# Performance work log

Measured on AMD Instinct MI355X. Metric: run time of the kernel, lower is better.

The kernel has to match this reference:

```python
"""Hybrid decoder trunk: DEPTH post-norm (DeepNorm) layers, each with three sub-layers.

  1. hybrid token mixer: ONE combined input projection whose columns are split
     among three parallel head groups (all reading the same post-normalised stream):
       A  short gated convolution   (4 channel groups, D_MODEL/4 channels)
       B  chunked causal gMLP        (4 head groups,   D_MODEL/4 channels)
       C  differential attention     (4 heads,         D_MODEL/2 channels)
     outputs concatenated over head groups -> ONE output projection.
  2. cross-attention (4 heads) into 256 memory tokens.
  3. dense SwiGLU FFN.
  Each sub-layer: x <- LayerNorm(alpha * x + sublayer(x)).
  T5 relative-position bias table (32 buckets) shared by all layers, added to
  the logits of both softmax maps of every differential-attention head.

Inputs:  x (BATCH, SEQ, D_MODEL), mem (BATCH, 256, D_MODEL), per-layer weights
         stacked along a leading DEPTH axis.
Output:  (BATCH, SEQ, D_MODEL)
"""
import math
import jax, jax.numpy as jnp
from jax import lax

D_MODEL = 2048
BATCH = 2
SEQ = 8192
DEPTH = 2

N_MEM = 256
MEM_HEADS = 4
MEM_HEAD_DIM = D_MODEL // MEM_HEADS
CONV_WIDTH = D_MODEL // 4
CONV_K = 3
GMLP_WIDTH = D_MODEL // 4
GMLP_GROUPS = 4
GMLP_GROUP_DIM = GMLP_WIDTH // GMLP_GROUPS
CHUNK = 128
DIFF_HEAD_DIM = 128
DIFF_WIDTH = D_MODEL // 2
DIFF_HEADS = DIFF_WIDTH // (2 * DIFF_HEAD_DIM)
Q_BLOCK = 128
MIX_WIDTH = CONV_WIDTH + GMLP_WIDTH + DIFF_WIDTH
SPLITS = (CONV_WIDTH, 2 * CONV_WIDTH, 3 * CONV_WIDTH,
          3 * CONV_WIDTH + GMLP_WIDTH, 3 * CONV_WIDTH + 2 * GMLP_WIDTH,
          3 * CONV_WIDTH + 2 * GMLP_WIDTH + DIFF_WIDTH,
          3 * CONV_WIDTH + 2 * GMLP_WIDTH + 2 * DIFF_WIDTH)
IN_COLS = 3 * CONV_WIDTH + 2 * GMLP_WIDTH + 3 * DIFF_WIDTH
NUM_BUCKETS = 32
MAX_DISTANCE = 128
BIAS_HEADS = 2 * DIFF_HEADS
D_FF = -(-8 * D_MODEL // (3 * 256)) * 256
ALPHA = (2 * DEPTH) ** 0.25
BETA = (8 * DEPTH) ** -0.25
LN_EPS = 1e-5


def layer_norm(x, g, b):
    xf = x.astype(jnp.float32)
    mu = jnp.mean(xf, axis=-1, keepdims=True)
    var = jnp.mean(jnp.square(xf - mu), axis=-1, keepdims=True)
    return ((xf - mu) * lax.rsqrt(var + LN_EPS) * g + b).astype(x.dtype)


def rms_norm(x, g):
    xf = x.astype(jnp.float32)
    return xf * lax.rsqrt(jnp.mean(xf * xf, axis=-1, keepdims=True) + LN_EPS) * g


def causal_bucket(n):
    max_exact = NUM_BUCKETS // 2
    nf = jnp.maximum(n, 1).astype(jnp.float32)
    large = max_exact + (jnp.log(nf / max_exact) / math.log(MAX_DISTANCE / max_exact)
                         * (NUM_BUCKETS - max_exact)).astype(jnp.int32)
    large = jnp.minimum(large, NUM_BUCKETS - 1)
    return jnp.where(n < max_exact, n, large)


def short_conv_mixer(b_gate, c_gate, h, conv_w):
    z = c_gate * h
    y = lax.conv_general_dilated(
        z, conv_w[:, None, :].astype(z.dtype), window_strides=(1,),
        padding=[(CONV_K - 1, 0)], dimension_numbers=('NWC', 'WIO', 'NWC'),
        feature_group_count=CONV_WIDTH)
    return b_gate * y


def chunk_gmlp_mixer(u, v, ln_g, ln_b, w_s, b_s):
    bsz, seq, _ = v.shape
    u = jax.nn.gelu(u)
    v = layer_norm(jax.nn.gelu(v), ln_g, ln_b)
    vc = v.reshape(bsz, seq // CHUNK, CHUNK, GMLP_GROUPS, GMLP_GROUP_DIM)
    causal = jnp.tril(jnp.ones((CHUNK, CHUNK), dtype=bool))
    ws = jnp.where(causal, w_s, jnp.zeros_like(w_s))
    sv = jnp.einsum('gts,bnsgc->bntgc', ws, vc) + jnp.transpose(b_s)[None, None, :, :, None]
    return u * sv.reshape(bsz, seq, GMLP_WIDTH)


def diff_attention(q, k, v, lam, lam_init, subln_g, bias_by_dist):
    bsz, seq = q.shape[0], q.shape[1]
    nb = seq // Q_BLOCK
    scale = DIFF_HEAD_DIM ** -0.5
    qb = jnp.moveaxis(q.reshape(bsz, nb, Q_BLOCK, DIFF_HEADS, 2, DIFF_HEAD_DIM), 1, 0)
    k_pos = jnp.arange(seq)

    def block(args):
        q_blk, i = args
        q_pos = i * Q_BLOCK + jnp.arange(Q_BLOCK)
        dist = q_pos[:, None] - k_pos[None, :]
        bias = jnp.transpose(bias_by_dist[jnp.maximum(dist, 0)], (2, 3, 0, 1))
        logits = jnp.einsum('bqhmd,bkhmd->bhmqk', q_blk, k).astype(jnp.float32) * scale + bias
        logits = jnp.where(dist >= 0, logits, -jnp.inf)
        p = jax.nn.softmax(logits, axis=-1)
        a = p[:, :, 0] - lam * p[:, :, 1]
        return jnp.einsum('bhqk,bkhe->bqhe', a, v)

    out = lax.map(block, (qb, jnp.arange(nb)))
    out = jnp.moveaxis(out, 0, 1).reshape(bsz, seq, DIFF_HEADS, 2 * DIFF_HEAD_DIM)
    out = rms_norm(out, subln_g) * (1.0 - lam_init)
    return out.reshape(bsz, seq, DIFF_WIDTH).astype(v.dtype)


def hybrid_mixer(x, lam_init, bias_by_dist, w_in, conv_w, gmlp_ln_g, gmlp_ln_b,
                 gmlp_ws, gmlp_bs, lambda_q, lambda_k, subln_g, w_out):
    bsz, seq, _ = x.shape
    proj = x @ w_in
    b_gate, c_gate, h, u, v, q, k, va = jnp.split(proj, SPLITS, axis=-1)
    y_a = short_conv_mixer(b_gate, c_gate, h, conv_w)
    y_b = chunk_gmlp_mixer(u, v, gmlp_ln_g, gmlp_ln_b, gmlp_ws, gmlp_bs)
    lq = lambda_q.astype(jnp.float32)
    lk = lambda_k.astype(jnp.float32)
    lam = jnp.exp(jnp.sum(lq[0] * lk[0])) - jnp.exp(jnp.sum(lq[1] * lk[1])) + lam_init
    y_c = diff_attention(q.reshape(bsz, seq, DIFF_HEADS, 2, DIFF_HEAD_DIM),
                         k.reshape(bsz, seq, DIFF_HEADS, 2, DIFF_HEAD_DIM),
                         va.reshape(bsz, seq, DIFF_HEADS, 2 * DIFF_HEAD_DIM),
                         lam, lam_init, subln_g, bias_by_dist)
    y = jnp.concatenate([y_a, y_b.astype(y_a.dtype), y_c.astype(y_a.dtype)], axis=-1)
    return y @ w_out


def memory_attention(x, mem, w_q, w_kv, w_o):
    bsz, seq, _ = x.shape
    n_mem = mem.shape[1]
    q = (x @ w_q).reshape(bsz, seq, MEM_HEADS, MEM_HEAD_DIM)
    kv = (mem @ w_kv).reshape(bsz, n_mem, 2, MEM_HEADS, MEM_HEAD_DIM)
    k, v = kv[:, :, 0], kv[:, :, 1]
    logits = jnp.einsum('bshd,bmhd->bhsm', q, k).astype(jnp.float32) * MEM_HEAD_DIM ** -0.5
    p = jax.nn.softmax(logits, axis=-1).astype(x.dtype)
    o = jnp.einsum('bhsm,bmhd->bshd', p, v).reshape(bsz, seq, MEM_HEADS * MEM_HEAD_DIM)
    return o @ w_o


def swiglu(x, w_gu, w_down):
    g, u = jnp.split(x @ w_gu, 2, axis=-1)
    return (jax.nn.silu(g) * u) @ w_down


def setup_inputs(seed: int = 0) -> dict:
    key = jax.random.key(seed)
    ks = jax.random.split(key, 32)
    f32 = jnp.float32

    def nrm(k, shape, scale):
        return jax.random.normal(k, shape, f32) * scale

    def gain(k, shape):
        return 1.0 + 0.02 * jax.random.normal(k, shape, f32)

    L = DEPTH
    return {
        "x": nrm(ks[0], (BATCH, SEQ, D_MODEL), 1.0),
        "mem": nrm(ks[1], (BATCH, N_MEM, D_MODEL), 1.0),
        "rel_bias": nrm(ks[2], (NUM_BUCKETS, BIAS_HEADS), 0.5),
        "w_in": nrm(ks[3], (L, D_MODEL, IN_COLS), D_MODEL ** -0.5),
        "conv_w": nrm(ks[4], (L, CONV_K, CONV_WIDTH), CONV_K ** -0.5),
        "gmlp_ln_g": gain(ks[5], (L, GMLP_WIDTH)),
        "gmlp_ln_b": nrm(ks[6], (L, GMLP_WIDTH), 0.02),
        "gmlp_ws": nrm(ks[7], (L, GMLP_GROUPS, CHUNK, CHUNK), CHUNK ** -0.5),
        "gmlp_bs": 1.0 + nrm(ks[8], (L, GMLP_GROUPS, CHUNK), 0.05),
        "diff_lambda_q": nrm(ks[9], (L, 2, DIFF_HEAD_DIM), 0.1),
        "diff_lambda_k": nrm(ks[10], (L, 2, DIFF_HEAD_DIM), 0.1),
        "diff_subln_g": gain(ks[11], (L, 2 * DIFF_HEAD_DIM)),
        "w_mix_out": nrm(ks[12], (L, MIX_WIDTH, D_MODEL), BETA * MIX_WIDTH ** -0.5),
        "ln_mix_g": gain(ks[13], (L, D_MODEL)),
        "ln_mix_b": nrm(ks[14], (L, D_MODEL), 0.02),
        "w_mem_q": nrm(ks[15], (L, D_MODEL, D_MODEL), D_MODEL ** -0.5),
        "w_mem_kv": nrm(ks[16], (L, D_MODEL, 2 * D_MODEL), D_MODEL ** -0.5),
        "w_mem_out": nrm(ks[17], (L, D_MODEL, D_MODEL), BETA * D_MODEL ** -0.5),
        "ln_mem_g": gain(ks[18], (L, D_MODEL)),
        "ln_mem_b": nrm(ks[19], (L, D_MODEL), 0.02),
        "w_ffn_gu": nrm(ks[20], (L, D_MODEL, 2 * D_FF), D_MODEL ** -0.5),
        "w_ffn_down": nrm(ks[21], (L, D_FF, D_MODEL), BETA * D_FF ** -0.5),
        "ln_ffn_g": gain(ks[22], (L, D_MODEL)),
        "ln_ffn_b": nrm(ks[23], (L, D_MODEL), 0.02),
    }


def reference(x, mem, rel_bias, w_in, conv_w, gmlp_ln_g, gmlp_ln_b, gmlp_ws, gmlp_bs,
              diff_lambda_q, diff_lambda_k, diff_subln_g, w_mix_out, ln_mix_g, ln_mix_b,
              w_mem_q, w_mem_kv, w_mem_out, ln_mem_g, ln_mem_b,
              w_ffn_gu, w_ffn_down, ln_ffn_g, ln_ffn_b):
    seq = x.shape[1]
    bias_by_dist = rel_bias.astype(jnp.float32)[causal_bucket(jnp.arange(seq))]
    bias_by_dist = bias_by_dist.reshape(seq, DIFF_HEADS, 2)
    for l in range(DEPTH):
        lam_init = 0.8 - 0.6 * math.exp(-0.3 * l)
        mix = hybrid_mixer(x, lam_init, bias_by_dist, w_in[l], conv_w[l], gmlp_ln_g[l],
                           gmlp_ln_b[l], gmlp_ws[l], gmlp_bs[l], diff_lambda_q[l],
                           diff_lambda_k[l], diff_subln_g[l], w_mix_out[l])
        x = layer_norm(ALPHA * x + mix, ln_mix_g[l], ln_mix_b[l])
        x = layer_norm(ALPHA * x + memory_attention(x, mem, w_mem_q[l], w_mem_kv[l], w_mem_out[l]),
                       ln_mem_g[l], ln_mem_b[l])
        x = layer_norm(ALPHA * x + swiglu(x, w_ffn_gu[l], w_ffn_down[l]),
                       ln_ffn_g[l], ln_ffn_b[l])
    return x
```

## Files before the change

kernel.hip:

```cpp
#include <hip/hip_runtime.h>
#include <hip/hip_cooperative_groups.h>
#include <hip/hip_bf16.h>
#include <cstdio>
#include <cstdint>
namespace cg = cooperative_groups;

constexpr int BATCH = 2, SEQ = 8192, DM = 2048, DEPTH = 2, T = BATCH * SEQ;
constexpr int NMEM = 256, INC = 5632, DFF = 5632;
constexpr float ALPHA = 1.4142135623730951f;
constexpr float LN_EPS = 1e-5f;
constexpr int NTHR = 512, NWAVES = 8;

constexpr size_t MiB = 1u << 20;
constexpr size_t WS_LAM = 0;
constexpr size_t WS_BTAB = 4096;
constexpr size_t WS_BAR = 512 * 1024;
constexpr size_t WS_C = 576 * 1024;
constexpr int C_Q = 0, C_GU = 4096, C_IN = 4096 + 22528, C_QK2 = 4096 + 22528 + 11264, C_LAYER = C_QK2 + 2048;
constexpr size_t WS_ST = 12 * MiB;
constexpr size_t WS_WTRIL = 1 * MiB;
constexpr size_t WS_MEMBF = 2 * MiB;
constexpr size_t WS_KV = 4 * MiB;
constexpr size_t WS_W = 16 * MiB;
constexpr size_t W_IN = 0, W_OUT = 22 * MiB, W_Q = 30 * MiB, W_KV = 38 * MiB, W_O = 54 * MiB, W_GU = 62 * MiB, W_D = 106 * MiB, W_LAYER = 128 * MiB;
// ... 419 lines not shown
#define VMW() asm volatile("s_waitcnt vmcnt(0)" ::: "memory")
#define VMWN(n) asm volatile("s_waitcnt vmcnt(%0)" :: "i"(n) : "memory")
#define SLOAD_H(Kp, Vp, k0) do { S.st_v0 = load8(ROW(Vp, k0, sr)); S.st_v1 = load8(ROW(Vp, k0, 32 + sr));              \
                         S.st_k0 = load8(ROW(Kp, k0, sr)); S.st_k1 = load8(ROW(Kp, k0, 32 + sr)); } while (0)
#define SWRITE_HK(bf) do { *(bf16x8*)(K_lds + (bf) * SHM_K + kws) = S.st_k0; *(bf16x8*)(K_lds + (bf) * SHM_K + kws + 32 * 256) = S.st_k1; } while (0)
#define SWRITE_HV(bf) do { *(bf16x8*)(V_lds + (bf) * SHM_V + vst0) = S.st_v0; *(bf16x8*)(V_lds + (bf) * SHM_V + vst1) = S.st_v1; } while (0)
#define SWRITE_H(bf) do { SWRITE_HV(bf); SWRITE_HK(bf); } while (0)
__device__ __forceinline__ void attn_prime(const BlockRef& cur, char* lds, Seam& S) {
    const int tid = ltid(), wid = __builtin_amdgcn_readfirstlane(tid >> 6), lane = tid & 63, r32 = lane & 31, hi = lane >> 5;
    const int sr = tid >> 4, sc = (tid & 15) * 8, kws = KSWZ(sr, sc * 2); char* K_lds = lds + 2 * SHM_V;
    const int kb0 = 0;
    for (int d0 = 0; d0 < 8; ++d0) S.qr[d0] = load8(cur.Q + (size_t)(wid * QBLK + r32) * D + d0 * 16 + hi * 8);
    SLOAD_H(cur.K, cur.V, kb0); VMW(); SWRITE_HK(0);
    __syncthreads();
}
__device__ __forceinline__ void attn_block(const BlockRef& cur, const BlockRef& nxt, char* lds, Seam& S) {
    const int tid = ltid(), wid = __builtin_amdgcn_readfirstlane(tid >> 6), lane = tid & 63, r32 = lane & 31, hi = lane >> 5;
    const int j_lo = 0;
    const int j_hi = (cur.P0 + QB - 1) / KVBLK + 1;
    const int NT = j_hi - j_lo;
    const int kbn = 0;
    const int qlo = cur.P0 + wid * QBLK, qm = qlo + r32 - 4 * hi;
    char* V_lds = lds; char* K_lds = lds + 2 * SHM_V;
    float* ws = (float*)(lds + 2 * SHM_V + 2 * SHM_K) + wid * 64; float* li_l = ws, * al_l = ws + 32;
    const float* bt = (const float*)(lds + BT_OFF) + cur.hm * 256;
    float m_reg = -1e30f, l_reg = 0; f32x16 o[4] = {};
    const int sr = tid >> 4, sc = (tid & 15) * 8, vst0 = v_st(sr, sc), vst1 = v_st(32 + sr, sc), kws = KSWZ(sr, sc * 2);
    const int vb0 = (int)(uintptr_t)V_lds + v_rd_base(lane);
    const bf16* Kh = cur.K; const bf16* Vh = cur.V;
#define RESC(a) do { if (__any((a) < 1.f)) { if (hi == 0) al_l[r32] = (a); asm volatile("s_waitcnt lgkmcnt(0)" ::: "memory");              \
                     for (int d_ = 0; d_ < 4; ++d_) for (int r = 0; r < 16; ++r) o[d_][r] *= al_l[crow(r, hi)]; } } while (0)
#define KBASE(t) ((j_lo + (t)) * KVBLK)
#define MASKT(P0_, P1_, t) do { const int kb_ = KBASE(t); if (kb_ + KVBLK - 1 > qlo - 128) bias_mask_tile(P0_, P1_, qm - kb_, bt); } while (0)
    constexpr int NQL = 8;
#define SEAM_K0() do { VMWN(NQL); SWRITE_HK(0); SBAR(); } while (0)
    f32x16 pA0, pA1, pB0, pB1; float mnA, mnB, alA, alB; bf16x8 pa0, pa1, pa2, pa3;
    SWRITE_HV(0); SBAR();
    if (NT > 1) { SLOAD_H(Kh, Vh, KBASE(1)); }
    SBAR(); qkt<0>(pA0, pA1, K_lds, r32, hi, S.qr);
    MASKT(pA0, pA1, 0); partialSM(pA0, pA1, m_reg, mnA, alA);
    if (NT > 1) { VMW(); SWRITE_H(1); }
    __syncthreads();
#define HALF_STEP(PX0, PX1, mnX, alX, PY0, PY1, alY, t, KB, VB, SB) do {                                                      \
        SBAR(); qkt<KB>(PX0, PX1, K_lds, r32, hi, S.qr);                                             \
        finishSM(PY0, PY1, alY, l_reg, pa0, pa1, pa2, pa3); SBAR();                                                           \
        if ((t) + 1 < NT) { SLOAD_H(Kh, Vh, KBASE((t) + 1)); SBAR(); }                                               \
        pv_tile<VB>(o, vb0, pa0, pa1, pa2, pa3); MASKT(PX0, PX1, (t)); partialSM(PX0, PX1, m_reg, mnX, alX);                                        \
        __syncthreads();                                                                                                      \
        if ((t) + 1 < NT) { VMW(); SWRITE_H(SB); }                                                                          \
        RESC(alX); __syncthreads(); } while (0)
    for (int t = 1; t + 1 < NT; t += 2) {
        HALF_STEP(pB0, pB1, mnB, alB, pA0, pA1, alA, t, 1, 0, 0);
        HALF_STEP(pA0, pA1, mnA, alA, pB0, pB1, alB, t + 1, 0, 1, 1);
    }
    const bool even = (NT & 1) == 0;
    if (even) { SBAR(); qkt<1>(pB0, pB1, K_lds, r32, hi, S.qr); SBAR(); }
    SLOAD_H(nxt.K, nxt.V, kbn); SBAR();
#pragma unroll
    for (int d0 = 0; d0 < 8; ++d0) S.qr[d0] = load8(nxt.Q + (size_t)(wid * QBLK + r32) * D + d0 * 16 + hi * 8);
    SBAR();
    finishSM(pA0, pA1, alA, l_reg, pa0, pa1, pa2, pa3); SBAR();
    pv_tile<0>(o, vb0, pa0, pa1, pa2, pa3);
    if (even) { MASKT(pB0, pB1, NT - 1); partialSM(pB0, pB1, m_reg, mnB, alB); __syncthreads(); RESC(alB);
        finishSM(pB0, pB1, alB, l_reg, pa0, pa1, pa2, pa3); SBAR(); pv_tile<1>(o, vb0, pa0, pa1, pa2, pa3); }
    SBAR(); SEAM_K0();
    if (hi == 0) li_l[r32] = l_reg; asm volatile("s_waitcnt lgkmcnt(0)" ::: "memory");
    float rli[16];
#pragma unroll
    for (int r = 0; r < 16; ++r) rli[r] = __builtin_amdgcn_rcpf(li_l[crow(r, hi)]);
    float* Ow = cur.O + (size_t)(wid * QBLK) * D;
#pragma unroll
    for (int r = 0; r < 16; ++r) { const int orow = crow(r, hi);
#pragma unroll
        for (int d0 = 0; d0 < 4; ++d0) { const float v = o[d0][r] * rli[r]; Ow[(size_t)orow * D + d0 * 32 + r32] = v; } }
    __syncthreads();
#undef RESC
#undef KBASE
#undef MASKT
#undef SEAM_K0
#undef HALF_STEP
}
#undef ROW
#undef VMW
#undef VMWN
#undef SLOAD_H
#undef SWRITE_HK
#undef SWRITE_HV
#undef SWRITE_H
}

namespace att2 {
using att::bf16; using att::D; using att::SHM_K; using att::SHM_V;
constexpr int L_V = 0, L_K = 65536, L_P = 98304, L_AL = 131072, L_FL = 132096, L_LB = 132224, L_BT = 133120;
struct Blk { const bf16* Q; const bf16* K; const bf16* V0; const bf16* V1; float* O0; float* O1; int P0; int hm; };
__device__ __forceinline__ void qkt_rt(f32x16& p0, f32x16& p1, const char* Kb, int r32, int hi, const bf16x8* qr) {
    p0 = f32x16{}; p1 = f32x16{};
    const char* kb[4];
#pragma unroll
    for (int dd = 0; dd < 4; ++dd) kb[dd] = Kb + KSWZ(r32, (dd * 16 + hi * 8) * 2);
#pragma unroll
    for (int d0 = 0; d0 < 8; ++d0) { const char* a = kb[d0 & 3] + (d0 >> 2) * 128;
        bf16x8 b0 = *reinterpret_cast<const bf16x8*>(a);
        bf16x8 b1 = *reinterpret_cast<const bf16x8*>(a + 32 * 256);
        p0 = __builtin_amdgcn_mfma_f32_32x32x16_bf16(b0, qr[d0], p0, 0, 0, 0);
        p1 = __builtin_amdgcn_mfma_f32_32x32x16_bf16(b1, qr[d0], p1, 0, 0, 0); }
}
#define A2_LOADT(t) do { const size_t ro_ = (size_t)((t) * 64 + sr) * D + sc; \
        sk0 = att::load8(c.K + ro_); sk1 = att::load8(c.K + ro_ + 32 * D); sv00 = att::load8(c.V0 + ro_); sv01 = att::load8(c.V0 + ro_ + 32 * D); sv10 = att::load8(c.V1 + ro_); sv11 = att::load8(c.V1 + ro_ + 32 * D); } while (0)
#define A2_WRITET(buf) do { char* kd_ = lds + L_K + (buf) * SHM_K; char* vd_ = lds + L_V + (buf) * 2 * SHM_V; \
        *(bf16x8*)(kd_ + kws) = sk0; *(bf16x8*)(kd_ + kws + 32 * 256) = sk1; *(bf16x8*)(vd_ + vst0) = sv00; *(bf16x8*)(vd_ + vst1) = sv01; *(bf16x8*)(vd_ + SHM_V + vst0) = sv10; *(bf16x8*)(vd_ + SHM_V + vst1) = sv11; } while (0)
__device__ __forceinline__ void attn2_block(const Blk& c, char* lds) {
    const int tid = ltid(), wid = __builtin_amdgcn_readfirstlane(tid >> 6), lane = tid & 63, r32 = lane & 31, hi = lane >> 5;
    const int g = wid & 3;
    const int NT = (c.P0 + 127) / 64 + 1;
    const int sr = tid >> 4, sc = (tid & 15) * 8, kws = KSWZ(sr, sc * 2), vst0 = att::v_st(sr, sc), vst1 = att::v_st(32 + sr, sc);
    bf16x8 sk0, sk1, sv00, sv01, sv10, sv11;
    float* ALb = (float*)(lds + L_AL) + g * 64; unsigned* FLb = (unsigned*)(lds + L_FL) + g * 2; float* LBb = (float*)(lds + L_LB) + g * 32;
    char* Pb = lds + L_P + g * 8192;
    A2_LOADT(0);
    if (wid < 4) {
        bf16x8 qr[8];
#pragma unroll
        for (int d0 = 0; d0 < 8; ++d0) qr[d0] = att::load8(c.Q + (size_t)(g * 32 + r32) * D + d0 * 16 + hi * 8);
        asm volatile("s_waitcnt vmcnt(0)" ::: "memory"); A2_WRITET(0); __syncthreads();
        const int qlo = c.P0 + g * 32, qm = qlo + r32 - 4 * hi;
        const float* bt = (const float*)(lds + L_BT) + c.hm * 256;
        float m_reg = -1e30f, l_reg = 0.f;
        for (int s = 0; s <= NT; ++s) {
            const int par = s & 1;
            if (s + 1 < NT) A2_LOADT(s + 1);
            SBAR();
            if (s < NT) {
                f32x16 p0, p1; float mn, al; bf16x8 pa0, pa1, pa2, pa3;
                qkt_rt(p0, p1, lds + L_K + par * SHM_K, r32, hi, qr);
                const int kb_ = s * 64;
                if (kb_ + 63 > qlo - 128) att::bias_mask_tile(p0, p1, qm - kb_, bt);
                att::partialSM(p0, p1, m_reg, mn, al);
                att::finishSM(p0, p1, al, l_reg, pa0, pa1, pa2, pa3);
                char* pw = Pb + par * 4096 + lane * 16;
                *(bf16x8*)(pw) = pa0; *(bf16x8*)(pw + 1024) = pa1; *(bf16x8*)(pw + 2048) = pa2; *(bf16x8*)(pw + 3072) = pa3;
                if (hi == 0) ALb[par * 32 + r32] = al;
                const bool resc = __any(al < 1.f);
                if (lane == 0) FLb[par] = resc ? 1u : 0u;
            }
            __syncthreads();
            if (s + 1 < NT) { asm volatile("s_waitcnt vmcnt(0)" ::: "memory"); A2_WRITET((s + 1) & 1); }
            __syncthreads();
        }
        if (hi == 0) LBb[r32] = l_reg;
        __syncthreads();
        __syncthreads();
    } else {
        asm volatile("s_waitcnt vmcnt(0)" ::: "memory"); A2_WRITET(0); __syncthreads();
        typedef att::s16x4 s16x4;
        f32x16 o[8];
#pragma unroll
        for (int d_ = 0; d_ < 8; ++d_) o[d_] = f32x16{};
        const int vbase = (int)(uintptr_t)(lds + L_V) + att::v_rd_base(lane) + (g >> 1) * SHM_V + (g & 1) * 1024;
        const float* ALall = (const float*)(lds + L_AL); const unsigned* FLall = (const unsigned*)(lds + L_FL); const char* Pall = lds + L_P;
        for (int s = 0; s <= NT; ++s) {
            if (s + 1 < NT) A2_LOADT(s + 1);
            SBAR();
            if (s >= 1) {
                const int par = (s - 1) & 1;
                const int vb = vbase + par * 2 * SHM_V;
                s16x4 vl[2][4], vh[2][4];
#define TRRD(dst, off) asm volatile("ds_read_b64_tr_b16 %0, %1 offset:%2" : "=&v"(dst) : "v"(vb), "i"(off) : "memory")
#define TRQ(dq) do { TRRD(vl[dq][0], (dq) * 512); TRRD(vh[dq][0], (dq) * 512 + 2048); TRRD(vl[dq][1], (dq) * 512 + 4096); TRRD(vh[dq][1], (dq) * 512 + 6144); \
                     TRRD(vl[dq][2], (dq) * 512 + 8192); TRRD(vh[dq][2], (dq) * 512 + 10240); TRRD(vl[dq][3], (dq) * 512 + 12288); TRRD(vh[dq][3], (dq) * 512 + 14336); } while (0)
                TRQ(0); TRQ(1);
#undef TRQ
#undef TRRD
#pragma unroll
                for (int rg = 0; rg < 4; ++rg) {
                    const unsigned fl = (unsigned)__builtin_amdgcn_readfirstlane((int)FLall[rg * 2 + par]);
                    if (fl) {
#pragma unroll
                        for (int r = 0; r < 16; ++r) { const float a_ = ALall[rg * 64 + par * 32 + att::crow(r, hi)]; o[rg * 2][r] *= a_; o[rg * 2 + 1][r] *= a_; } }
                    const char* pr = Pall + rg * 8192 + par * 4096 + lane * 16;
                    const bf16x8 pa0 = *(const bf16x8*)(pr), pa1 = *(const bf16x8*)(pr + 1024), pa2 = *(const bf16x8*)(pr + 2048), pa3 = *(const bf16x8*)(pr + 3072);
                    asm volatile("s_waitcnt lgkmcnt(0)" ::: "memory"); SBAR();
#pragma unroll
                    for (int dq = 0; dq < 2; ++dq) {
                        o[rg * 2 + dq] = __builtin_amdgcn_mfma_f32_32x32x16_bf16(pa0, (bf16x8){vl[dq][0][0], vl[dq][0][1], vl[dq][0][2], vl[dq][0][3], vh[dq][0][0], vh[dq][0][1], vh[dq][0][2], vh[dq][0][3]}, o[rg * 2 + dq], 0, 0, 0);
                        o[rg * 2 + dq] = __builtin_amdgcn_mfma_f32_32x32x16_bf16(pa1, (bf16x8){vl[dq][1][0], vl[dq][1][1], vl[dq][1][2], vl[dq][1][3], vh[dq][1][0], vh[dq][1][1], vh[dq][1][2], vh[dq][1][3]}, o[rg * 2 + dq], 0, 0, 0);
                        o[rg * 2 + dq] = __builtin_amdgcn_mfma_f32_32x32x16_bf16(pa2, (bf16x8){vl[dq][2][0], vl[dq][2][1], vl[dq][2][2], vl[dq][2][3], vh[dq][2][0], vh[dq][2][1], vh[dq][2][2], vh[dq][2][3]}, o[rg * 2 + dq], 0, 0, 0);
                        o[rg * 2 + dq] = __builtin_amdgcn_mfma_f32_32x32x16_bf16(pa3, (bf16x8){vl[dq][3][0], vl[dq][3][1], vl[dq][3][2], vl[dq][3][3], vh[dq][3][0], vh[dq][3][1], vh[dq][3][2], vh[dq][3][3]}, o[rg * 2 + dq], 0, 0, 0); }
                }
            }
            __syncthreads();
            if (s + 1 < NT) { asm volatile("s_waitcnt vmcnt(0)" ::: "memory"); A2_WRITET((s + 1) & 1); }
            __syncthreads();
        }
        __syncthreads();
        float* Ow = ((g >> 1) ? c.O1 : c.O0) + (g & 1) * 64 + r32;
        const float* LBall = (const float*)(lds + L_LB);
#pragma unroll
        for (int rg = 0; rg < 4; ++rg)
#pragma unroll
            for (int r = 0; r < 16; ++r) { const int orow = rg * 32 + att::crow(r, hi); const float rl = __builtin_amdgcn_rcpf(LBall[orow]);
                Ow[(size_t)orow * D] = o[rg * 2][r] * rl; Ow[(size_t)orow * D + 32] = o[rg * 2 + 1][r] * rl; }
        __syncthreads();
    }
}
#undef A2_LOADT
#undef A2_WRITET
}


#define XB_TMO      128
#define XB_XCNT(j)  (256  + 64 * (j))
#define XB_XSUB(j)  (1280 + 64 * (j))
#define XB_XGEN(j)  (2304 + 64 * (j))
#define XB_TOP      3328
#define XB_TOPGEN   3392
#define XCD_BAR_WORDS 3456
#define XB_SPIN_CAP (1u << 18)
__device__ __forceinline__ unsigned xb_ld(unsigned* p)              { return __hip_atomic_load(p, __ATOMIC_RELAXED, __HIP_MEMORY_SCOPE_AGENT); }
__device__ __forceinline__ unsigned xb_add(unsigned* p, unsigned v) { return __hip_atomic_fetch_add(p, v, __ATOMIC_RELAXED, __HIP_MEMORY_SCOPE_AGENT); }
__device__ __forceinline__ unsigned xb_xcc_id() { return (unsigned)__builtin_amdgcn_s_getreg((3 << 11) | 20) & 0xFu; }
#define XB_SPIN(cond, bar) do { unsigned _sp = 0; while (cond) { __builtin_amdgcn_s_sleep(1); \
    if ((++_sp & 255u) == 0u) { if (xb_ld(&(bar)[XB_TMO])) break; if (_sp > XB_SPIN_CAP) { atomicAdd(&(bar)[XB_TMO], 1u); break; } } } } while (0)
struct XcdBarrier { unsigned* bar; unsigned x; volatile LAS unsigned* st; };
__device__ __forceinline__ XcdBarrier xcd_barrier_post(unsigned* bar, volatile LAS unsigned* st) {
    XcdBarrier b; b.bar = bar; b.x = xb_xcc_id(); b.st = st;
    if (threadIdx.x == 0) (void)xb_add(&bar[XB_XCNT(b.x)], 1u);
    return b;
}
__device__ __forceinline__ void xcd_barrier_complete(unsigned* bar, unsigned x, unsigned& nloc, unsigned& nx) {
    const unsigned G = gridDim.x * gridDim.y * gridDim.z;
    unsigned sum, cnt, mine, sp = 0u;
    for (;;) {
        sum = 0u; cnt = 0u; mine = 0u;
#pragma unroll
        for (unsigned j = 0; j < 16; ++j) { const unsigned c = xb_ld(&bar[XB_XCNT(j)]); sum += c; cnt += (c > 0u) ? 1u : 0u; mine = (j == x) ? c : mine; }
        if (sum == G) break;
        __builtin_amdgcn_s_sleep(1);
        if ((++sp & 255u) == 0u) { if (xb_ld(&bar[XB_TMO])) break; if (sp > XB_SPIN_CAP) { atomicAdd(&bar[XB_TMO], 1u); break; } }
    }
    nloc = mine > 0u ? mine : 1u; nx = cnt > 0u ? cnt : 1u;
}
__device__ __forceinline__ void xcd_barrier(const XcdBarrier& b) {
    asm volatile("s_waitcnt vmcnt(0)" ::: "memory");
    __syncthreads();
    if (threadIdx.x == 0) {
        unsigned* bar = b.bar;
        __builtin_amdgcn_s_waitcnt(0);
        unsigned nloc = b.st[0], nx = b.st[1];
        if (nloc == 0u) { xcd_barrier_complete(bar, b.x, nloc, nx); b.st[0] = nloc; b.st[1] = nx; }
        const unsigned old = xb_add(&bar[XB_XSUB(b.x)], 1u);
        const unsigned gen = old / nloc;
        if (old + 1u == (gen + 1u) * nloc) {
            __builtin_amdgcn_fence(__ATOMIC_RELEASE, "agent");
            asm volatile("s_waitcnt vmcnt(0)" ::: "memory");
            const unsigned og = xb_add(&bar[XB_TOP], 1u);
            const unsigned tg = og / nx;
            if (og + 1u == (tg + 1u) * nx) xb_add(&bar[XB_TOPGEN], 1u);
            else XB_SPIN(xb_ld(&bar[XB_TOPGEN]) == tg, bar);
            __builtin_amdgcn_fence(__ATOMIC_ACQUIRE, "agent");
            xb_add(&bar[XB_XGEN(b.x)], 1u);
            asm volatile("s_waitcnt vmcnt(0)" ::: "memory");
        } else {
            XB_SPIN(xb_ld(&bar[XB_XGEN(b.x)]) == gen, bar);
            __builtin_amdgcn_fence(__ATOMIC_ACQUIRE, "agent");
            asm volatile("s_waitcnt vmcnt(0)" ::: "memory");
        }
    }
    __syncthreads();
}

struct Args { const float* in[24]; float* out; unsigned char* ws; };

__device__ __forceinline__ void p0_transpose_item(const float* W, int K, int N, bf16_t* WT, int swiglu, const float* gk, const float* bk, float* c1, float* c2, LAS float* scr, int item, int lane) {
    const int nblk = N / 64, kb = item / nblk, nb = item % nblk, k0 = 64 * kb, n0 = 64 * nb;
    const float* src = W + (size_t)(k0 + (lane >> 4)) * N + n0 + (lane & 15) * 4;
    f32x4 v[16];
#pragma unroll
    for (int i = 0; i < 16; ++i) v[i] = *(const f32x4*)(src + (size_t)(4 * i) * N);
#pragma unroll
    for (int i = 0; i < 16; ++i) { LAS float* d = scr + (4 * i + (lane >> 4)) * 65 + (lane & 15) * 4; d[0] = v[i][0]; d[1] = v[i][1]; d[2] = v[i][2]; d[3] = v[i][3]; }
    asm volatile("s_waitcnt lgkmcnt(0)" ::: "memory");
    int r0 = n0;
    if (swiglu) { const int half = n0 / DFF, idx = n0 % DFF; r0 = 256 * (idx / 128) + 128 * half + (idx % 128); }
    const int c = lane & 7;
    float g8[8], b8[8];
#pragma unroll
    for (int e = 0; e < 8; ++e) { g8[e] = gk ? gk[k0 + 8 * c + e] : 1.f; b8[e] = gk ? bk[k0 + 8 * c + e] : 0.f; }
#pragma unroll
    for (int j = 0; j < 8; ++j) { const int n = (lane >> 3) + 8 * j; const LAS float* q = scr + (8 * c) * 65 + n;
        float w8[8];
#pragma unroll
        for (int e = 0; e < 8; ++e) w8[e] = q[e * 65];
        u32x4 o; o.x = cvt_pk_bf16(w8[0] * g8[0], w8[1] * g8[1]); o.y = cvt_pk_bf16(w8[2] * g8[2], w8[3] * g8[3]); o.z = cvt_pk_bf16(w8[4] * g8[4], w8[5] * g8[5]); o.w = cvt_pk_bf16(w8[6] * g8[6], w8[7] * g8[7]);
        *(u32x4*)(WT + (size_t)(r0 + n) * K + k0 + 8 * c) = o;
        if (gk) {
            float s1 = ((bf_lo(o.x) + bf_hi(o.x)) + (bf_lo(o.y) + bf_hi(o.y))) + ((bf_lo(o.z) + bf_hi(o.z)) + (bf_lo(o.w) + bf_hi(o.w)));
            float s2 = ((w8[0] * b8[0] + w8[1] * b8[1]) + (w8[2] * b8[2] + w8[3] * b8[3])) + ((w8[4] * b8[4] + w8[5] * b8[5]) + (w8[6] * b8[6] + w8[7] * b8[7]));
            s1 += __shfl_xor(s1, 1); s1 += __shfl_xor(s1, 2); s1 += __shfl_xor(s1, 4); s2 += __shfl_xor(s2, 1); s2 += __shfl_xor(s2, 2); s2 += __shfl_xor(s2, 4);
            if (c == 0) { unsafeAtomicAdd(c1 + r0 + n, s1); unsafeAtomicAdd(c2 + r0 + n, s2); }
        } }
    asm volatile("s_waitcnt lgkmcnt(0)" ::: "memory");
}

__device__ __forceinline__ void p0_wq_item(const float* W, bf16_t* WN, const float* gk, const float* bk, float* bW, int item, int lane) {
    const int kb = item >> 5, jb = item & 31, k0 = 64 * kb, j0 = 64 * jb, cg8 = lane & 7, kr = lane >> 3;
    float sacc[8];
#pragma unroll
    for (int e = 0; e < 8; ++e) sacc[e] = 0.f;
#pragma unroll
    for (int i = 0; i < 8; ++i) { const int k = k0 + 8 * i + kr; const float* src = W + (size_t)k * DM + j0 + 8 * cg8;
        const f32x4 v0 = *(const f32x4*)src, v1 = *(const f32x4*)(src + 4); const float g = gk[k], bb = bk[k];
        u32x4 o; o.x = cvt_pk_bf16(v0[0] * g, v0[1] * g); o.y = cvt_pk_bf16(v0[2] * g, v0[3] * g); o.z = cvt_pk_bf16(v1[0] * g, v1[1] * g); o.w = cvt_pk_bf16(v1[2] * g, v1[3] * g);
        *(u32x4*)(WN + (size_t)k * DM + j0 + 8 * cg8) = o;
#pragma unroll
        for (int e = 0; e < 4; ++e) { sacc[e] += bb * v0[e]; sacc[4 + e] += bb * v1[e]; } }
#pragma unroll
    for (int e = 0; e < 8; ++e) { float v = sacc[e]; v += __shfl_xor(v, 8); v += __shfl_xor(v, 16); v += __shfl_xor(v, 32); if (kr == 0) unsafeAtomicAdd(bW + j0 + 8 * cg8 + e, v); }
}

__device__ __forceinline__ int causal_bucket(int n) {
    if (n < 16) return n;
    const float nf = (float)n;
    int large = 16 + (int)(logf(nf / 16.f) / 2.0794415416798357f * 16.f);
    return large < 31 ? large : 31;
}

__device__ __forceinline__ size_t zero_opaque() { size_t z = 0; asm volatile("" : "+s"(z)); return z; }
__device__ __forceinline__ const float* inp_ptr(const Args& a, int k) { return a.in[k] + zero_opaque(); }
#define INP(k) inp_ptr(a, k)
__device__ __forceinline__ unsigned char* ws_opaque(const Args& a) { return a.ws + zero_opaque(); }
__device__ __forceinline__ float* out_opaque(const Args& a) { return a.out + zero_opaque(); }
#define WSP(type, off) ((type*)(ws_opaque(a) + (off)))
__global__ void __launch_bounds__(NTHR, 2) mega_fwd(Args a) {
    extern __shared__ __attribute__((aligned(16))) unsigned char lds[];
    cg::grid_group grid = cg::this_grid();
    volatile LAS unsigned* bst = (volatile LAS unsigned*)((LAS unsigned char*)lds + LDS_BYTES - 64);
    if (threadIdx.x == 0) { bst[0] = 0u; bst[1] = 0u; }
    __syncthreads();
    const XcdBarrier xbar = xcd_barrier_post((unsigned*)(a.ws + WS_BAR), bst);
#define GRID_BAR() xcd_barrier(xbar)
    const int G = gridDim.x;
    const int NGW = G * NWAVES, NGT = G * NTHR;
    {
        PH_IDS;
        unsigned char* ws = ws_opaque(a);
        float* lamp = (float*)(ws + WS_LAM); float* btab = (float*)(ws + WS_BTAB); bf16_t* wtril = (bf16_t*)(ws + WS_WTRIL); bf16_t* membf = (bf16_t*)(ws + WS_MEMBF); bf16_t* XN = (bf16_t*)(ws + WS_XN);
        LAS float* scr = (LAS float*)((LAS unsigned char*)lds + wave * 17408);
        constexpr int I_IN = 32 * 88, I_SQ = 32 * 32, I_KV = 32 * 64, I_GU = 32 * 176, I_D = 88 * 32;
        constexpr int PER_LAYER = I_IN + 3 * I_SQ + I_KV + I_GU + I_D;
        for (int it = gw; it < 2 * PER_LAYER; it += NGW) {
            const int l = it / PER_LAYER; int r = it % PER_LAYER;
            unsigned char* wl = ws + WS_W + (size_t)l * W_LAYER;
            float* cl = (float*)(ws + WS_C) + (size_t)l * C_LAYER;
            if (r < I_IN) { const bool f = l > 0;
// ... 301 lines not shown
```

Before: 5.015 ms.

## Repartition PV waves so each owns a row group across full head dim

The consumer waves in the differential-attention PV stage now each own one 32-row group and compute all 128 output columns for both value halves, using a shared pv_tile helper. Previously each wave owned a 64-column slice across all four row groups and needed a wave barrier per row group. The change removes the per-row-group barriers and the repeated reads of P and alpha from other waves' slots. In exchange each wave reads the full V tile from LDS, which adds LDS traffic and register pressure, and output stores follow a different pattern.

```diff
diff --git a/kernel.hip b/kernel.hip
--- a/kernel.hip
+++ b/kernel.hip
@@ -595,54 +595,41 @@
         __syncthreads();
     } else {
         asm volatile("s_waitcnt vmcnt(0)" ::: "memory"); A2_WRITET(0); __syncthreads();
-        typedef att::s16x4 s16x4;
         f32x16 o[8];
 #pragma unroll
         for (int d_ = 0; d_ < 8; ++d_) o[d_] = f32x16{};
-        const int vbase = (int)(uintptr_t)(lds + L_V) + att::v_rd_base(lane) + (g >> 1) * SHM_V + (g & 1) * 1024;
-        const float* ALall = (const float*)(lds + L_AL); const unsigned* FLall = (const unsigned*)(lds + L_FL); const char* Pall = lds + L_P;
+        const int vbase = (int)(uintptr_t)(lds + L_V) + att::v_rd_base(lane);
         for (int s = 0; s <= NT; ++s) {
             if (s + 1 < NT) A2_LOADT(s + 1);
             SBAR();
             if (s >= 1) {
                 const int par = (s - 1) & 1;
+                const unsigned fl = (unsigned)__builtin_amdgcn_readfirstlane((int)FLb[par]);
+                if (fl) {
+#pragma unroll
+                    for (int r = 0; r < 16; ++r) { const float a = ALb[par * 32 + att::crow(r, hi)];
+#pragma unroll
+                        for (int d_ = 0; d_ < 8; ++d_) o[d_][r] *= a; } }
+                const char* pr = Pb + par * 4096 + lane * 16;
+                const bf16x8 pa0 = *(const bf16x8*)(pr), pa1 = *(const bf16x8*)(pr + 1024), pa2 = *(const bf16x8*)(pr + 2048), pa3 = *(const bf16x8*)(pr + 3072);
                 const int vb = vbase + par * 2 * SHM_V;
-                s16x4 vl[2][4], vh[2][4];
-#define TRRD(dst, off) asm volatile("ds_read_b64_tr_b16 %0, %1 offset:%2" : "=&v"(dst) : "v"(vb), "i"(off) : "memory")
-#define TRQ(dq) do { TRRD(vl[dq][0], (dq) * 512); TRRD(vh[dq][0], (dq) * 512 + 2048); TRRD(vl[dq][1], (dq) * 512 + 4096); TRRD(vh[dq][1], (dq) * 512 + 6144); \
-                     TRRD(vl[dq][2], (dq) * 512 + 8192); TRRD(vh[dq][2], (dq) * 512 + 10240); TRRD(vl[dq][3], (dq) * 512 + 12288); TRRD(vh[dq][3], (dq) * 512 + 14336); } while (0)
-                TRQ(0); TRQ(1);
-#undef TRQ
-#undef TRRD
-#pragma unroll
-                for (int rg = 0; rg < 4; ++rg) {
-                    const unsigned fl = (unsigned)__builtin_amdgcn_readfirstlane((int)FLall[rg * 2 + par]);
-                    if (fl) {
-#pragma unroll
-                        for (int r = 0; r < 16; ++r) { const float a_ = ALall[rg * 64 + par * 32 + att::crow(r, hi)]; o[rg * 2][r] *= a_; o[rg * 2 + 1][r] *= a_; } }
-                    const char* pr = Pall + rg * 8192 + par * 4096 + lane * 16;
-                    const bf16x8 pa0 = *(const bf16x8*)(pr), pa1 = *(const bf16x8*)(pr + 1024), pa2 = *(const bf16x8*)(pr + 2048), pa3 = *(const bf16x8*)(pr + 3072);
-                    asm volatile("s_waitcnt lgkmcnt(0)" ::: "memory"); SBAR();
-#pragma unroll
-                    for (int dq = 0; dq < 2; ++dq) {
-                        o[rg * 2 + dq] = __builtin_amdgcn_mfma_f32_32x32x16_bf16(pa0, (bf16x8){vl[dq][0][0], vl[dq][0][1], vl[dq][0][2], vl[dq][0][3], vh[dq][0][0], vh[dq][0][1], vh[dq][0][2], vh[dq][0][3]}, o[rg * 2 + dq], 0, 0, 0);
-                        o[rg * 2 + dq] = __builtin_amdgcn_mfma_f32_32x32x16_bf16(pa1, (bf16x8){vl[dq][1][0], vl[dq][1][1], vl[dq][1][2], vl[dq][1][3], vh[dq][1][0], vh[dq][1][1], vh[dq][1][2], vh[dq][1][3]}, o[rg * 2 + dq], 0, 0, 0);
-                        o[rg * 2 + dq] = __builtin_amdgcn_mfma_f32_32x32x16_bf16(pa2, (bf16x8){vl[dq][2][0], vl[dq][2][1], vl[dq][2][2], vl[dq][2][3], vh[dq][2][0], vh[dq][2][1], vh[dq][2][2], vh[dq][2][3]}, o[rg * 2 + dq], 0, 0, 0);
-                        o[rg * 2 + dq] = __builtin_amdgcn_mfma_f32_32x32x16_bf16(pa3, (bf16x8){vl[dq][3][0], vl[dq][3][1], vl[dq][3][2], vl[dq][3][3], vh[dq][3][0], vh[dq][3][1], vh[dq][3][2], vh[dq][3][3]}, o[rg * 2 + dq], 0, 0, 0); }
-                }
+                att::pv_tile<0>(o, vb, pa0, pa1, pa2, pa3);
+                att::pv_tile<0>(o + 4, vb + SHM_V, pa0, pa1, pa2, pa3);
             }
             __syncthreads();
             if (s + 1 < NT) { asm volatile("s_waitcnt vmcnt(0)" ::: "memory"); A2_WRITET((s + 1) & 1); }
             __syncthreads();
         }
         __syncthreads();
-        float* Ow = ((g >> 1) ? c.O1 : c.O0) + (g & 1) * 64 + r32;
-        const float* LBall = (const float*)(lds + L_LB);
-#pragma unroll
-        for (int rg = 0; rg < 4; ++rg)
-#pragma unroll
-            for (int r = 0; r < 16; ++r) { const int orow = rg * 32 + att::crow(r, hi); const float rl = __builtin_amdgcn_rcpf(LBall[orow]);
-                Ow[(size_t)orow * D] = o[rg * 2][r] * rl; Ow[(size_t)orow * D + 32] = o[rg * 2 + 1][r] * rl; }
+        float rli[16];
+#pragma unroll
+        for (int r = 0; r < 16; ++r) rli[r] = __builtin_amdgcn_rcpf(LBb[att::crow(r, hi)]);
+#pragma unroll
+        for (int hf = 0; hf < 2; ++hf) { float* Ow = (hf ? c.O1 : c.O0) + (size_t)(g * 32) * D;
+#pragma unroll
+            for (int r = 0; r < 16; ++r) { const int orow = att::crow(r, hi);
+#pragma unroll
+                for (int d0 = 0; d0 < 4; ++d0) Ow[(size_t)orow * D + d0 * 32 + r32] = o[hf * 4 + d0][r] * rli[r]; } }
         __syncthreads();
     }
 }
```

New measurement: 5.000 ms. No clear change (-0.3%).
